# Optimization experiments

Hardware: AMD Instinct MI355X
Metric: run time of the kernel (lower is better)

Reference implementation:

```python
"""Hybrid bidirectional encoder trunk (2 layers), conditioned by adaLN, applied to two request groups with shared weights.

Inputs:
  x_prompt (BATCH, SEQ, D_MODEL), x_sample (DEC_BATCH, DEC_SEQ, D_MODEL)
  c_prompt (BATCH, D_MODEL), c_sample (DEC_BATCH, D_MODEL)   per-sequence conditioning vectors
  weights (shared by both groups)
Outputs: (y_prompt (BATCH, SEQ, D_MODEL), y_sample (DEC_BATCH, DEC_SEQ, D_MODEL))

Layer l even: [short gated conv (A) || Conformer conv module (B)] -> SwiGLU FFN
Layer l odd : [chunked spatial-gating MLP (C) || Fourier mixing (D)] -> SwiGLU FFN
Each sub-layer: x = x + gate * f(RMSNorm(x) * (1 + scale) + shift), (shift, scale, gate) from c.
"""
import jax, jax.numpy as jnp
from jax import lax

D_MODEL = 1024
BATCH = 8
SEQ = 8192
DEPTH = 2
DEC_BATCH = 2
DEC_SEQ = 16384

N_EVEN = (DEPTH + 1) // 2
N_ODD = DEPTH // 2
D_A = 512
D_B = 512
K_A = 3
K_B = 31
D_C = 768
H_C = 6
DH_C = D_C // H_C
CHUNK = 128
D_D = 256
G_D = 4
DG_D = D_D // G_D
D_FF = ((8 * D_MODEL // 3 + 255) // 256) * 256
N_MOD = 6
EPS = 1e-6


def rmsnorm(x, g):
    x32 = x.astype(jnp.float32)
    y = x32 * lax.rsqrt(jnp.mean(x32 * x32, axis=-1, keepdims=True) + EPS)
    return y.astype(x.dtype) * g


def layernorm(x, g, b):
    x32 = x.astype(jnp.float32)
    mu = jnp.mean(x32, axis=-1, keepdims=True)
    var = jnp.mean(jnp.square(x32 - mu), axis=-1, keepdims=True)
    y = (x32 - mu) * lax.rsqrt(var + EPS)
    return y.astype(x.dtype) * g + b


def depthwise_conv(x, w):
    k, ch = w.shape
    return lax.conv_general_dilated(
        x, w[:, None, :].astype(x.dtype), window_strides=(1,), padding=[(k // 2, k // 2)],
        dimension_numbers=("NWC", "WIO", "NWC"), feature_group_count=ch)


def mixer_ab(h, w_in, conv_a, conv_b_w, conv_b_b, ln_g, ln_b, w_out):
    p = h @ w_in
    a_b, a_c, a_x, b_val, b_gate = jnp.split(
        p, [D_A, 2 * D_A, 3 * D_A, 3 * D_A + D_B], axis=-1)
    y_a = a_b * depthwise_conv(a_c * a_x, conv_a)
    g = b_val * jax.nn.sigmoid(b_gate)
    z = depthwise_conv(g, conv_b_w) + conv_b_b
    y_b = jax.nn.silu(layernorm(z, ln_g, ln_b))
    return jnp.concatenate([y_a, y_b], axis=-1) @ w_out


def mixer_cd(h, w_in, ln_g, ln_b, w_s, b_s, w_out):
    bsz, s, _ = h.shape
    p = h @ w_in
    u, v, f = jnp.split(p, [D_C, 2 * D_C], axis=-1)
    v = layernorm(v, ln_g, ln_b)
    vc = v.reshape(bsz, s // CHUNK, CHUNK, H_C, DH_C)
    sv = jnp.einsum('hpq,bnqhd->bnphd', w_s, vc) + b_s.T[None, None, :, :, None]
    y_c = u * sv.reshape(bsz, s, D_C)
    fg = f.reshape(bsz, s, G_D, DG_D).astype(jnp.float32)
    y_d = jnp.fft.fftn(fg, axes=(1, 3), norm="ortho").real.astype(h.dtype).reshape(bsz, s, D_D)
    return jnp.concatenate([y_c, y_d], axis=-1) @ w_out


def swiglu(h, w_in, w_out):
    gate, up = jnp.split(h @ w_in, 2, axis=-1)
    return (jax.nn.silu(gate) * up) @ w_out


def trunk(x, c, ada_w, ada_b, mix_norm_g, ffn_norm_g,
          ab_w_in, ab_conv_a, ab_conv_b_w, ab_conv_b_b, ab_ln_g, ab_ln_b, ab_w_out,
          cd_w_in, cd_ln_g, cd_ln_b, cd_w_s, cd_b_s, cd_w_out,
          ffn_w_in, ffn_w_out, final_g):
    sc = jax.nn.silu(c)
    for l in range(DEPTH):
        mod = (sc @ ada_w[l] + ada_b[l])[:, None, :]
        sh1, sc1, g1, sh2, sc2, g2 = jnp.split(mod, N_MOD, axis=-1)
        h = rmsnorm(x, mix_norm_g[l]) * (1 + sc1) + sh1
        if l % 2 == 0:
            i = l // 2
            m = mixer_ab(h, ab_w_in[i], ab_conv_a[i], ab_conv_b_w[i], ab_conv_b_b[i],
                         ab_ln_g[i], ab_ln_b[i], ab_w_out[i])
        else:
            i = l // 2
            m = mixer_cd(h, cd_w_in[i], cd_ln_g[i], cd_ln_b[i], cd_w_s[i], cd_b_s[i], cd_w_out[i])
        x = x + g1 * m
        h = rmsnorm(x, ffn_norm_g[l]) * (1 + sc2) + sh2
        x = x + g2 * swiglu(h, ffn_w_in[l], ffn_w_out[l])
    return rmsnorm(x, final_g)


def setup_inputs(seed: int = 0) -> dict:
    key = jax.random.key(seed)
    ks = jax.random.split(key, 32)
    f32 = jnp.float32
    D = D_MODEL

    def nrm(k, shape, scale):
        return jax.random.normal(k, shape, f32) * scale

    return {
        "x_prompt": nrm(ks[0], (BATCH, SEQ, D), 1.0),
        "x_sample": nrm(ks[1], (DEC_BATCH, DEC_SEQ, D), 1.0),
        "c_prompt": nrm(ks[2], (BATCH, D), 1.0),
        "c_sample": nrm(ks[3], (DEC_BATCH, D), 1.0),
        "ada_w": nrm(ks[4], (DEPTH, D, N_MOD * D), D ** -0.5),
        "ada_b": nrm(ks[5], (DEPTH, N_MOD * D), 0.02),
        "mix_norm_g": 1.0 + nrm(ks[6], (DEPTH, D), 0.02),
        "ffn_norm_g": 1.0 + nrm(ks[7], (DEPTH, D), 0.02),
        "ab_w_in": nrm(ks[8], (N_EVEN, D, 3 * D_A + 2 * D_B), D ** -0.5),
        "ab_conv_a": nrm(ks[9], (N_EVEN, K_A, D_A), K_A ** -0.5),
        "ab_conv_b_w": nrm(ks[10], (N_EVEN, K_B, D_B), K_B ** -0.5),
        "ab_conv_b_b": nrm(ks[11], (N_EVEN, D_B), 0.02),
        "ab_ln_g": 1.0 + nrm(ks[12], (N_EVEN, D_B), 0.02),
        "ab_ln_b": nrm(ks[13], (N_EVEN, D_B), 0.02),
        "ab_w_out": nrm(ks[14], (N_EVEN, D_A + D_B, D), (D_A + D_B) ** -0.5),
        "cd_w_in": nrm(ks[15], (N_ODD, D, 2 * D_C + D_D), D ** -0.5),
        "cd_ln_g": 1.0 + nrm(ks[16], (N_ODD, D_C), 0.02),
        "cd_ln_b": nrm(ks[17], (N_ODD, D_C), 0.02),
        "cd_w_s": nrm(ks[18], (N_ODD, H_C, CHUNK, CHUNK), CHUNK ** -0.5),
        "cd_b_s": nrm(ks[19], (N_ODD, H_C, CHUNK), 0.02),
        "cd_w_out": nrm(ks[20], (N_ODD, D_C + D_D, D), (D_C + D_D) ** -0.5),
        "ffn_w_in": nrm(ks[21], (DEPTH, D, 2 * D_FF), D ** -0.5),
        "ffn_w_out": nrm(ks[22], (DEPTH, D_FF, D), D_FF ** -0.5),
        "final_g": 1.0 + nrm(ks[23], (D,), 0.02),
    }


def reference(x_prompt, x_sample, c_prompt, c_sample, ada_w, ada_b, mix_norm_g, ffn_norm_g,
              ab_w_in, ab_conv_a, ab_conv_b_w, ab_conv_b_b, ab_ln_g, ab_ln_b, ab_w_out,
              cd_w_in, cd_ln_g, cd_ln_b, cd_w_s, cd_b_s, cd_w_out,
              ffn_w_in, ffn_w_out, final_g):
    y_prompt = trunk(x_prompt, c_prompt, ada_w, ada_b, mix_norm_g, ffn_norm_g,
                     ab_w_in, ab_conv_a, ab_conv_b_w, ab_conv_b_b, ab_ln_g, ab_ln_b, ab_w_out,
                     cd_w_in, cd_ln_g, cd_ln_b, cd_w_s, cd_b_s, cd_w_out,
                     ffn_w_in, ffn_w_out, final_g)
    y_sample = trunk(x_sample, c_sample, ada_w, ada_b, mix_norm_g, ffn_norm_g,
                     ab_w_in, ab_conv_a, ab_conv_b_w, ab_conv_b_b, ab_ln_g, ab_ln_b, ab_w_out,
                     cd_w_in, cd_ln_g, cd_ln_b, cd_w_s, cd_b_s, cd_w_out,
                     ffn_w_in, ffn_w_out, final_g)
    return (y_prompt, y_sample)
```

## Files before the change

kernel.hip:

```cpp
#include <hip/hip_runtime.h>
#include <hip/hip_cooperative_groups.h>
#include <cstdio>
namespace cg = cooperative_groups;

namespace pg8 {
#define PG8_LAS __attribute__((address_space(3)))
typedef unsigned short bf16_t;
typedef short bf16x8 __attribute__((ext_vector_type(8)));
typedef float f32x4 __attribute__((ext_vector_type(4)));
typedef unsigned u32x4 __attribute__((ext_vector_type(4)));
constexpr int BM = 256, BK = 64, HALF = 128, HTB = HALF * BK * 2  , STAGE_BYTES = 8 * HTB, NXCD = 8, WGM = 8;

__host__ __device__ __forceinline__ int lds_byte(int r, int c) { const int st = (r >> 4) * 2 + (c >> 5), rr = r & 15, cc = c & 31, ob = rr * 64 + cc * 2; return st * 1024 + (ob ^ (((ob >> 9) & 1) << 5)); }
__host__ __device__ __forceinline__ void stage_rc(int b, int& R, int& C) { const int st = b / 1024, sb = b % 1024, swz = sb ^ (((sb >> 9) & 1) << 5); R = (st >> 1) * 16 + swz / 64; C = (st & 1) * 32 + (swz % 64) / 2; }
__host__ __device__ __forceinline__ int perm32(int rho) { const int n = rho >> 4, i = rho & 15; return 8 * (i >> 2) + 4 * n + (i & 3); }

struct Unit { int pm, pn; };
struct Gemm { const bf16_t* A; const bf16_t* Bt; int M, N, K; size_t bseq; };
__device__ __forceinline__ int seq_of_pm(int pm) { return pm < 256 ? (pm >> 5) : 8 + ((pm - 256) >> 6); }

struct StaticOrder {
    int nM, nN, nwg, G, c;
    __host__ __device__ void init(int M, int N, int G_, int c_) { nM = M / BM; nN = N / BM; nwg = nM * nN; G = G_; c = c_; }
    __host__ __device__ bool next(int i, Unit& u) const {
        const long L = (long)i * G + c; if (L >= nwg) return false;
        int wgid = (int)L; { const int q = nwg / NXCD, r = nwg % NXCD, xcd = wgid % NXCD, off = wgid / NXCD; wgid = (xcd < r ? xcd * (q + 1) : r * (q + 1) + (xcd - r) * q) + off; }
        const int nig = WGM * nN, gid = wgid / nig, fm = gid * WGM, gsz = (nM - fm) < WGM ? (nM - fm) : WGM;
        u.pm = fm + ((wgid % nig) % gsz); u.pn = (wgid % nig) / gsz; return true;
    }
    __device__ __forceinline__ void a_ready(const Unit&) const {}
    __device__ __forceinline__ void done(const Unit&) const {}
};
__device__ __forceinline__ unsigned cvt_pk_bf16(float lo, float hi) { unsigned r; asm volatile("v_cvt_pk_bf16_f32 %0, %1, %2" : "=v"(r) : "v"(lo), "v"(hi)); return r; }
template <class Epi, class Sched>
__device__ __forceinline__ void gemm_phase(PG8_LAS unsigned char* lds, const Gemm g, const Sched& S, const Epi& E) {
    int tid = threadIdx.x; asm volatile("" : "+v"(tid)); const int wid = __builtin_amdgcn_readfirstlane(tid >> 6), lane = tid & 63, wr = wid >> 2, wc = wid & 3, fr = lane & 15, fq = lane >> 4;
    const int K = g.K, nt = K / BK;
    unsigned voffA[2], voffB[2];
#pragma unroll
    for (int i = 0; i < 2; ++i) { int R, C; stage_rc(tid * 16 + i * 8192, R, C); const int Rb = Epi::PERM ? ((R & ~31) + perm32(R & 31)) : R;
        voffA[i] = (unsigned)(R * K + C) * 2u; voffB[i] = (unsigned)(Rb * K + C) * 2u; }
    const size_t kstep = (size_t)(BK * 2);
    const size_t hstep = (size_t)HALF * K * 2;
    const size_t tstep = 2 * hstep;
    const unsigned ldsw = (unsigned)wid * 1024u;
    const int aoff = lds_byte(wr * 64 + fr, fq * 8), boff = lds_byte(wc * 32 + fr, fq * 8);
#define PG8_SA(b, h) (((b) * 2 + (h)) * HTB)
#define PG8_SB(b, h) ((4 + (b) * 2 + (h)) * HTB)
#define PG8_STAGE(bufoff, gbase, voff) do { _Pragma("unroll") for (int _i = 0; _i < 2; ++_i) \
        __builtin_amdgcn_global_load_lds((const unsigned*)((const char*)(gbase) + (voff)[_i]), (PG8_LAS unsigned*)(lds + (bufoff) + ldsw + _i * 8192), 16, 0, 0); } while (0)
#define PG8_LDA(dst, b, h) do { _Pragma("unroll") for (int m = 0; m < 4; ++m) _Pragma("unroll") for (int k = 0; k < 2; ++k) dst[m][k] = *(const PG8_LAS bf16x8*)(lds + PG8_SA(b, h) + aoff + m * 2048 + k * 1024); } while (0)
#define PG8_LDB(dst, b, h) do { _Pragma("unroll") for (int n = 0; n < 2; ++n) _Pragma("unroll") for (int k = 0; k < 2; ++k) dst[n][k] = *(const PG8_LAS bf16x8*)(lds + PG8_SB(b, h) + boff + n * 2048 + k * 1024); } while (0)
#define PG8_MMA(ai, bj, At, Bt) do { __builtin_amdgcn_s_setprio(1); _Pragma("unroll") for (int m = 0; m < 4; ++m) _Pragma("unroll") for (int n = 0; n < 2; ++n) _Pragma("unroll") for (int k = 0; k < 2; ++k) \
        acc[ai][bj][m][n] = __builtin_amdgcn_mfma_f32_16x16x32_bf16(Bt[n][k], At[m][k], acc[ai][bj][m][n], 0, 0, 0); __builtin_amdgcn_s_setprio(0); } while (0)
#define PG8_WAIT_V(n) asm volatile("s_waitcnt vmcnt(" #n ")" ::: "memory")
#define PG8_WAIT_L(n) asm volatile("s_waitcnt lgkmcnt(" #n ")" ::: "memory")
#define PG8_BAR __builtin_amdgcn_s_barrier()
#define PG8_SCHED __builtin_amdgcn_sched_barrier(0)
    Unit cur, nxt; int ui = 0;
    if (!S.next(0, cur)) return;
    f32x4 acc[2][2][4][2];
#pragma unroll
    for (int a = 0; a < 2; ++a)
#pragma unroll
        for (int b = 0; b < 2; ++b)
#pragma unroll
            for (int m = 0; m < 4; ++m)
#pragma unroll
                for (int n = 0; n < 2; ++n) acc[a][b][m][n] = (f32x4){0.f, 0.f, 0.f, 0.f};
    bf16x8 At[4][2], B0[2][2], B1[2][2];
    const char* cA = (const char*)g.A + (size_t)cur.pm * tstep; const char* cB = (const char*)g.Bt + (size_t)cur.pn * tstep + (size_t)seq_of_pm(cur.pm) * g.bseq;
    S.a_ready(cur);
    PG8_STAGE(PG8_SB(0, 0), cB, voffB); PG8_STAGE(PG8_SA(0, 0), cA, voffA); PG8_STAGE(PG8_SB(0, 1), cB + hstep, voffB); PG8_STAGE(PG8_SA(0, 1), cA + hstep, voffA);
    if (wr == 1) PG8_BAR;
    PG8_WAIT_V(4); PG8_BAR;
    PG8_STAGE(PG8_SB(1, 0), cB + kstep, voffB); PG8_STAGE(PG8_SA(1, 0), cA + kstep, voffA); PG8_STAGE(PG8_SB(1, 1), cB + hstep + kstep, voffB);
    PG8_WAIT_V(6); PG8_BAR;
    for (;;) {
        const bool has_next = S.next(ui + 1, nxt);
        const char* nA = has_next ? (const char*)g.A + (size_t)nxt.pm * tstep : cA; const char* nB = has_next ? (const char*)g.Bt + (size_t)nxt.pn * tstep + (size_t)seq_of_pm(nxt.pm) * g.bseq : cB;
        for (int t = 0; t < nt; t += 2) {
            const bool last = (t == nt - 2);
            const char* a1 = cA + (size_t)(t + 1) * kstep;
            const char* a2 = last ? nA : cA + (size_t)(t + 2) * kstep; const char* b2 = last ? nB : cB + (size_t)(t + 2) * kstep;
            const char* a3 = a2 + kstep; const char* b3 = b2 + kstep;
            if (last && has_next) S.a_ready(nxt);
            PG8_LDB(B0, 0, 0); PG8_SCHED; PG8_LDA(At, 0, 0); PG8_STAGE(PG8_SA(1, 1), a1 + hstep, voffA);
            PG8_WAIT_L(8); PG8_BAR; PG8_WAIT_L(0); PG8_MMA(0, 0, At, B0); PG8_BAR; PG8_SCHED;
            PG8_LDB(B1, 0, 1); PG8_STAGE(PG8_SB(0, 0), b2, voffB);
            PG8_BAR; PG8_WAIT_L(0); PG8_MMA(0, 1, At, B1); PG8_BAR;
            PG8_LDA(At, 0, 1); PG8_STAGE(PG8_SA(0, 0), a2, voffA);
            PG8_BAR; PG8_WAIT_L(0); PG8_MMA(1, 0, At, B0); PG8_BAR; PG8_SCHED;
            PG8_STAGE(PG8_SB(0, 1), b2 + hstep, voffB);
            PG8_WAIT_V(6); PG8_BAR; PG8_MMA(1, 1, At, B1); PG8_BAR;
            PG8_LDB(B0, 1, 0); PG8_SCHED; PG8_LDA(At, 1, 0); PG8_STAGE(PG8_SA(0, 1), a2 + hstep, voffA);
            PG8_WAIT_L(8); PG8_BAR; PG8_WAIT_L(0); PG8_MMA(0, 0, At, B0); PG8_BAR; PG8_SCHED;
            PG8_LDB(B1, 1, 1); PG8_STAGE(PG8_SB(1, 0), b3, voffB);
            PG8_BAR; PG8_WAIT_L(0); PG8_MMA(0, 1, At, B1); PG8_BAR;
            PG8_LDA(At, 1, 1); PG8_STAGE(PG8_SA(1, 0), a3, voffA);
            PG8_BAR; PG8_WAIT_L(0); PG8_MMA(1, 0, At, B0); PG8_BAR; PG8_SCHED;
            PG8_STAGE(PG8_SB(1, 1), b3 + hstep, voffB);
            PG8_WAIT_V(6); PG8_BAR; PG8_MMA(1, 1, At, B1); PG8_BAR;
        }
        if constexpr (!Epi::AFTER_DRAIN) { E(acc, cur, wr, wc, fr, fq); S.done(cur); }
        if (!has_next) break;
#pragma unroll
        for (int a = 0; a < 2; ++a)
#pragma unroll
            for (int b = 0; b < 2; ++b)
#pragma unroll
                for (int m = 0; m < 4; ++m)
#pragma unroll
                    for (int n = 0; n < 2; ++n) acc[a][b][m][n] = (f32x4){0.f, 0.f, 0.f, 0.f};
        cur = nxt; cA = nA; cB = nB; ++ui;
    }
    PG8_WAIT_V(0);
    if (wr == 0) PG8_BAR;
    PG8_BAR;
    if constexpr (Epi::AFTER_DRAIN) { E.fused(acc, cur, wr, wc, fr, fq, lds, wid, lane); S.done(cur); }
#undef PG8_SA
#undef PG8_SB
#undef PG8_STAGE
#undef PG8_LDA
#undef PG8_LDB
#undef PG8_MMA
#undef PG8_WAIT_V
#undef PG8_WAIT_L
#undef PG8_BAR
#undef PG8_SCHED
}
}


using pg8::bf16_t; using pg8::bf16x8; using pg8::f32x4; using pg8::u32x4; using pg8::Unit;
// ... 24 lines not shown
constexpr size_t WS_END = WS_BAR + 16384;
constexpr size_t DO_U = 0;
constexpr size_t DO_WCD = DO_U + (size_t)T_TOK * 1024 * 2;
constexpr size_t DO_WF1 = DO_WCD + (size_t)10 * 2048 * 1024 * 2;
constexpr size_t DO_END = DO_WF1 + (size_t)10 * 5632 * 1024 * 2;
static_assert(DO_END <= (size_t)T_TOK * 1024 * 4, "d_out scratch overflow");

#ifndef PROBE_SYNCS
#define PROBE_SYNCS 0
#endif
#ifndef PROBE_SG
#define PROBE_SG 0
#endif
#ifndef PROBE_HOT
#define PROBE_HOT 0
#endif
#ifndef PROBE_MASK
#define PROBE_MASK 0
#endif
struct Params { const float* in[24]; float* out; unsigned char* ws; int ph_lo, ph_hi; };

__device__ __forceinline__ int tid_opaque() { int t = threadIdx.x; asm volatile("" : "+v"(t)); return t; }
__device__ __forceinline__ int seq_of(int row) { return row < T_P ? (row >> 13) : 8 + ((row - T_P) >> 14); }
__device__ __forceinline__ float bf2f(unsigned short b) { return __uint_as_float(((unsigned)b) << 16); }
__device__ __forceinline__ unsigned pk2(float lo, float hi) { return pg8::cvt_pk_bf16(lo, hi); }
__device__ __forceinline__ float sigm(float x) { return __builtin_amdgcn_rcpf(1.0f + __builtin_amdgcn_exp2f(-1.44269504f * x)); }
__device__ __forceinline__ float wave_sum(float v) {
#pragma unroll
    for (int o = 32; o >= 1; o >>= 1) v += __shfl_xor(v, o);
    return v;
}

template <int KIND> struct EpiAct {
    static constexpr bool PERM = true, AFTER_DRAIN = false;
    bf16_t* O; int ldc; const float* rowpart; const float* bias; int nbias;
    __device__ __forceinline__ void operator()(const f32x4 (&acc)[2][2][4][2], const Unit& u, int wr, int wc, int fr, int fq) const {
        asm volatile("" : "+v"(fr), "+v"(fq));
        const int row0 = u.pm * 256 + wr * 64 + fr;
        float rs[2][4]; f32x4 bv[2][2];
        if (rowpart) {
#pragma unroll
            for (int ai = 0; ai < 2; ++ai)
#pragma unroll
                for (int m = 0; m < 4; ++m) { const f32x4 pv = *(const f32x4*)(rowpart + (size_t)(row0 + ai * 128 + m * 16) * 16 + 4 * fq);
                    float ss = (pv[0] + pv[1]) + (pv[2] + pv[3]); ss += __shfl_xor(ss, 16); ss += __shfl_xor(ss, 32);
                    rs[ai][m] = __builtin_amdgcn_rsqf(ss * (1.0f / 1024.0f) + EPSV); }
            const float* bp = bias + (size_t)seq_of(u.pm * 256) * nbias + u.pn * 256 + wc * 32 + 8 * fq;
#pragma unroll
            for (int bj = 0; bj < 2; ++bj)
#pragma unroll
                for (int n = 0; n < 2; ++n) bv[bj][n] = *(const f32x4*)(bp + bj * 128 + 4 * n);
        } else {
#pragma unroll
            for (int ai = 0; ai < 2; ++ai)
#pragma unroll
                for (int m = 0; m < 4; ++m) rs[ai][m] = 1.0f;
#pragma unroll
            for (int bj = 0; bj < 2; ++bj)
#pragma unroll
                for (int n = 0; n < 2; ++n) bv[bj][n] = (f32x4){0.f, 0.f, 0.f, 0.f};
        }
        int mode, colbase;
        if (KIND == 2) { mode = 0; colbase = u.pn * 256; }
        else if (KIND == 1) { mode = 3; colbase = u.pn * 128; }
        else { if (u.pn < 2) { mode = 0; colbase = u.pn * 256; } else if (u.pn < 6) { mode = 1; colbase = 512 + (u.pn - 2) * 128; } else { mode = 2; colbase = 1024 + (u.pn - 6) * 128; } }
        const int col0 = colbase + wc * 32 + 8 * fq;
#pragma unroll
        for (int ai = 0; ai < 2; ++ai)
#pragma unroll
            for (int m = 0; m < 4; ++m) { bf16_t* rowp = O + (size_t)(row0 + ai * 128 + m * 16) * ldc + col0;
                const float sc = rs[ai][m];
                const f32x4 a0 = acc[ai][0][m][0] * sc + bv[0][0], a1 = acc[ai][0][m][1] * sc + bv[0][1], b0 = acc[ai][1][m][0] * sc + bv[1][0], b1 = acc[ai][1][m][1] * sc + bv[1][1];
                if (mode == 0) {
                    u32x4 w; w.x = pk2(a0[0], a0[1]); w.y = pk2(a0[2], a0[3]); w.z = pk2(a1[0], a1[1]); w.w = pk2(a1[2], a1[3]);
                    __builtin_nontemporal_store(w, (u32x4*)rowp);
                    w.x = pk2(b0[0], b0[1]); w.y = pk2(b0[2], b0[3]); w.z = pk2(b1[0], b1[1]); w.w = pk2(b1[2], b1[3]);
                    __builtin_nontemporal_store(w, (u32x4*)(rowp + 128));
                } else {
                    float r[8];
#pragma unroll
                    for (int j = 0; j < 4; ++j) {
                        if (mode == 1) { r[j] = a0[j] * b0[j]; r[4 + j] = a1[j] * b1[j]; }
                        else if (mode == 2) { r[j] = a0[j] * sigm(b0[j]); r[4 + j] = a1[j] * sigm(b1[j]); }
                        else { r[j] = a0[j] * sigm(a0[j]) * b0[j]; r[4 + j] = a1[j] * sigm(a1[j]) * b1[j]; } }
                    u32x4 w; w.x = pk2(r[0], r[1]); w.y = pk2(r[2], r[3]); w.z = pk2(r[4], r[5]); w.w = pk2(r[6], r[7]);
                    __builtin_nontemporal_store(w, (u32x4*)rowp); }
            }
    }
};
template <bool SRC_F32> struct EpiRes {
    static constexpr bool PERM = true, AFTER_DRAIN = false;
    const float* src0; const float* src1; bf16_t* X; const float* gate; float* rowpart;
    __device__ __forceinline__ void operator()(const f32x4 (&acc)[2][2][4][2], const Unit& u, int wr, int wc, int fr, int fq) const {
        asm volatile("" : "+v"(fr), "+v"(fq));
        const int rowl = wr * 64 + fr, col0 = u.pn * 256 + wc * 32 + 8 * fq, rbase = u.pm * 256;
        const int seq = seq_of(rbase);
        const float* gp = gate + (size_t)seq * 6144 + col0;
        f32x4 gv[2][2];
#pragma unroll
        for (int bj = 0; bj < 2; ++bj)
#pragma unroll
            for (int n = 0; n < 2; ++n) gv[bj][n] = *(const f32x4*)(gp + bj * 128 + 4 * n);
        bf16_t* xb = X + (size_t)rbase * 1024 + col0;
        const float* sb = (rbase < T_P) ? src0 + (size_t)rbase * 1024 + col0 : src1 + (size_t)(rbase - T_P) * 1024 + col0;
#pragma unroll
        for (int ai = 0; ai < 2; ++ai) {
            f32x4 sv[4][2][2];
            if (SRC_F32) {
#pragma unroll
                for (int m = 0; m < 4; ++m)
#pragma unroll
                    for (int bj = 0; bj < 2; ++bj)
#pragma unroll
                        for (int n = 0; n < 2; ++n) sv[m][bj][n] = *(const f32x4*)(sb + (size_t)(rowl + ai * 128 + m * 16) * 1024 + bj * 128 + 4 * n);
            } else {
                u32x4 raw[4][2];
#pragma unroll
                for (int m = 0; m < 4; ++m)
#pragma unroll
                    for (int bj = 0; bj < 2; ++bj) raw[m][bj] = *(const u32x4*)(xb + (size_t)(rowl + ai * 128 + m * 16) * 1024 + bj * 128);
#pragma unroll
                for (int m = 0; m < 4; ++m)
#pragma unroll
                    for (int bj = 0; bj < 2; ++bj) { const u32x4 r = raw[m][bj];
// ... 168 lines not shown
    for (int row = blockIdx.x * 8 + wave; row < T_TOK; row += 2 * nw) {
        u32x4 v[2][2]; f32x4 pp[2][4];
#pragma unroll
        for (int r = 0; r < 2; ++r) { const int rr = (row + r * nw < T_TOK) ? row + r * nw : row;
#pragma unroll
            for (int i = 0; i < 2; ++i) v[r][i] = *(const u32x4*)(X + (size_t)rr * 1024 + i * 512 + lane * 8);
#pragma unroll
            for (int i = 0; i < 4; ++i) pp[r][i] = *(const f32x4*)(rowpart + (size_t)rr * 16 + i * 4); }
#pragma unroll
        for (int r = 0; r < 2; ++r) { const int rr = row + r * nw; if (rr >= T_TOK) break;
            float ss = 0.f;
#pragma unroll
            for (int i = 0; i < 4; ++i) ss += (pp[r][i][0] + pp[r][i][1]) + (pp[r][i][2] + pp[r][i][3]);
            const float rstd = __builtin_amdgcn_rsqf(ss * (1.0f / 1024.0f) + EPSV);
            float* xp = out + (size_t)rr * 1024;
#pragma unroll
            for (int i = 0; i < 2; ++i) { const u32x4 q = v[r][i];
                const f32x4 a = (f32x4){__uint_as_float(q.x << 16), __uint_as_float(q.x & 0xffff0000u), __uint_as_float(q.y << 16), __uint_as_float(q.y & 0xffff0000u)};
                const f32x4 b = (f32x4){__uint_as_float(q.z << 16), __uint_as_float(q.z & 0xffff0000u), __uint_as_float(q.w << 16), __uint_as_float(q.w & 0xffff0000u)};
                *(f32x4*)(xp + i * 512 + lane * 8) = a * rstd * gv[2 * i]; *(f32x4*)(xp + i * 512 + lane * 8 + 4) = b * rstd * gv[2 * i + 1]; } }
    }
}
__device__ __forceinline__ void tile_store_scaled(const float* tile, bf16_t* __restrict__ dst, size_t seqstride, const float* __restrict__ avec, int n0, int k0) {
    const int tid = threadIdx.x, n = tid >> 3, k8 = (tid & 7) * 8;
    float f[8];
#pragma unroll
    for (int i = 0; i < 8; ++i) f[i] = tile[(k8 + i) * 65 + n];
#pragma unroll 2
    for (int sq = 0; sq < 10; ++sq) { const f32x4 a0 = *(const f32x4*)(avec + (size_t)sq * 6144 + k0 + k8), a1 = *(const f32x4*)(avec + (size_t)sq * 6144 + k0 + k8 + 4);
        u32x4 w; w.x = pk2(f[0] * a0[0], f[1] * a0[1]); w.y = pk2(f[2] * a0[2], f[3] * a0[3]); w.z = pk2(f[4] * a1[0], f[5] * a1[1]); w.w = pk2(f[6] * a1[2], f[7] * a1[3]);
        *(u32x4*)(dst + (size_t)sq * seqstride + (size_t)(n0 + n) * 1024 + k0 + k8) = w; }
}
__device__ void phase_wscaled(const Params& p, unsigned char* smem) {
    const int tid = tid_opaque(), G = gridDim.x, bid = blockIdx.x;
    const float* mod = (const float*)(p.ws + WS_MOD);
    float* tile = (float*)smem;
    float* trig = tile + 64 * 65;
    float* ft = trig + 128;
    if (tid < 64) { const float rev = (float)tid * (1.0f / 64.0f); trig[tid] = __builtin_amdgcn_cosf(rev); trig[64 + tid] = __builtin_amdgcn_sinf(rev); }
    __syncthreads();
    for (int id = bid; id < 3264; id += G) {
        const float* src; int ld, c0, k0, n0; bf16_t* dst; size_t sstr; const float* avec; bool fold = false; int fg = 0;
        if (id < 1408) { const int kt = id & 15, nt = id >> 4; src = p.in[21]; ld = 5632; k0 = kt * 64; n0 = nt * 64; c0 = map_ffn(n0); dst = (bf16_t*)(p.ws + WS_WF0); sstr = (size_t)5632 * 1024; avec = mod + 4 * 1024; }
        else if (id < 1792) { const int i2 = id - 1408, kt = i2 & 15, nt = i2 >> 4; src = p.in[15]; ld = 1792; k0 = kt * 64; n0 = nt * 64; c0 = n0; dst = (bf16_t*)((unsigned char*)p.out + DO_WCD); sstr = (size_t)2048 * 1024; avec = mod + 61440 + 1 * 1024; }
        else if (id < 1856) { const int i2 = id - 1792, kt = i2 & 15; fg = i2 >> 4; src = p.in[15]; ld = 1792; k0 = kt * 64; n0 = 0; c0 = 1536 + 64 * fg; dst = (bf16_t*)((unsigned char*)p.out + DO_WCD); sstr = (size_t)2048 * 1024; avec = mod + 61440 + 1 * 1024; fold = true; }
        else { const int i2 = id - 1856, kt = i2 & 15, nt = i2 >> 4; src = p.in[21] + (size_t)1024 * 5632; ld = 5632; k0 = kt * 64; n0 = nt * 64; c0 = map_ffn(n0); dst = (bf16_t*)((unsigned char*)p.out + DO_WF1); sstr = (size_t)5632 * 1024; avec = mod + 61440 + 4 * 1024; }
        tile_load(src, ld, c0, k0, tile);
        __syncthreads();
        if (!fold) tile_store_scaled(tile, dst, sstr, avec, n0, k0);
        else {
            const int np = tid >> 2, part = np >> 6, k2 = np & 63, kq = tid & 3;
            const float* tr = trig + part * 64;
            float a[16];
#pragma unroll
            for (int i = 0; i < 16; ++i) a[i] = 0.f;
            for (int n2 = 0; n2 < 64; ++n2) { const float t = tr[(k2 * n2) & 63];
#pragma unroll
                for (int i = 0; i < 16; ++i) a[i] = fmaf(tile[(kq * 16 + i) * 65 + n2], t, a[i]); }
#pragma unroll
            for (int i = 0; i < 16; ++i) ft[part * 64 * 65 + (kq * 16 + i) * 65 + k2] = a[i];
            __syncthreads();
            tile_store_scaled(ft, dst, sstr, avec, 1536 + fg * 64, k0);
            tile_store_scaled(ft + 64 * 65, dst, sstr, avec, 1536 + 256 + fg * 64, k0);
        }
        __syncthreads();
    }
}
__device__ void phase_bias(const Params& p, unsigned char* smem) {
    const int tid = tid_opaque(), lane = tid & 63, wave = tid >> 6, nw = gridDim.x * 8;
    float* sh = (float*)smem;
    const float* mod = (const float*)(p.ws + WS_MOD);
    float* biasb = (float*)(p.ws + WS_BIAS);
#pragma unroll 1
    for (int c = 0; c < 3; ++c) {
        const int N = (c == 1) ? 2048 : 5632;
        const float* shp = mod + (size_t)(c == 0 ? 0 : 1) * 61440 + (c == 1 ? 0 : 3) * 1024;
        const bf16_t* Bt = c == 0 ? (const bf16_t*)(p.ws + WS_WFFN_IN) : c == 1 ? (const bf16_t*)(p.ws + WS_WCD_IN) : (const bf16_t*)(p.ws + WS_WFFN_IN) + (size_t)5632 * 1024;
        float* bo = biasb + (c == 0 ? 0 : c == 1 ? 56320 : 56320 + 20480);
        __syncthreads();
        for (int i = tid; i < 10240; i += 512) sh[i] = shp[(size_t)(i >> 10) * 6144 + (i & 1023)];
        __syncthreads();
        for (int n = blockIdx.x * 8 + wave; n < N; n += nw) {
            const u32x4 w0 = *(const u32x4*)(Bt + (size_t)n * 1024 + lane * 16), w1 = *(const u32x4*)(Bt + (size_t)n * 1024 + lane * 16 + 8);
            float wf[16];
#pragma unroll
            for (int e = 0; e < 4; ++e) { wf[2 * e] = __uint_as_float(w0[e] << 16); wf[2 * e + 1] = __uint_as_float(w0[e] & 0xffff0000u); wf[8 + 2 * e] = __uint_as_float(w1[e] << 16); wf[8 + 2 * e + 1] = __uint_as_float(w1[e] & 0xffff0000u); }
            float my = 0.f;
#pragma unroll
            for (int sq = 0; sq < 10; ++sq) { float d = 0.f;
#pragma unroll
                for (int q = 0; q < 4; ++q) { const f32x4 b = *(const f32x4*)(sh + sq * 1024 + lane * 16 + q * 4); d += wf[q * 4] * b[0] + wf[q * 4 + 1] * b[1] + wf[q * 4 + 2] * b[2] + wf[q * 4 + 3] * b[3]; }
                d = wave_sum(d); if (lane == sq) my = d; }
            if (lane < 10) bo[(size_t)lane * N + n] = my;
        }
    }
    __syncthreads();
}

__device__ void phase_conv(const Params& p, unsigned char* smem) {
    const int tid = tid_opaque(), lane = tid & 63, wave = tid >> 6;
    const bf16_t* P0 = (const bf16_t*)(p.ws + WS_P);
    bf16_t* U = (bf16_t*)((unsigned char*)p.out + DO_U);
    bf16_t* gt = (bf16_t*)smem;
    float* zt = (float*)(smem + 94 * 1024);
    const float* wa = p.in[9];
    const float* wb = p.in[10];
    float w[31];
#pragma unroll
    for (int k = 0; k < 31; ++k) w[k] = wb[k * 512 + tid];
    const float bias = p.in[11][tid];
    float lg[8], lb[8];
#pragma unroll
    for (int i = 0; i < 8; ++i) { lg[i] = p.in[12][lane * 8 + i]; lb[i] = p.in[13][lane * 8 + i]; }
    for (int tile = blockIdx.x; tile < T_TOK / 64; tile += gridDim.x) {
        const int t0 = tile * 64, seq = seq_of(t0);
        const int s0 = seq < 8 ? seq * 8192 : T_P + (seq - 8) * 16384, s1 = s0 + (seq < 8 ? 8192 : 16384);
        for (int i = tid; i < 94 * 64; i += 512) { const int r = i >> 6, ch = i & 63, tok = t0 - 15 + r;
            u32x4 v = (u32x4){0u, 0u, 0u, 0u};
            if (tok >= s0 && tok < s1) v = *(const u32x4*)(P0 + (size_t)tok * 1536 + 1024 + ch * 8);
            *(u32x4*)(gt + r * 512 + ch * 8) = v; }
#pragma unroll 4
        for (int j = 0; j < 8; ++j) { const int i = tid + 512 * j, t = i >> 6, ch = i & 63, tok = t0 + t, c0 = ch * 8;
            const bf16_t* rp = P0 + (size_t)tok * 1536;
            const u32x4 ab = *(const u32x4*)(rp + c0), x0 = *(const u32x4*)(rp + 512 + c0);
            u32x4 xm = (u32x4){0u, 0u, 0u, 0u}, xp = (u32x4){0u, 0u, 0u, 0u};
            if (tok - 1 >= s0) xm = *(const u32x4*)(rp - 1536 + 512 + c0);
            if (tok + 1 < s1) xp = *(const u32x4*)(rp + 1536 + 512 + c0);
            const f32x4 w0a = *(const f32x4*)(wa + c0), w0b = *(const f32x4*)(wa + c0 + 4), w1a = *(const f32x4*)(wa + 512 + c0), w1b = *(const f32x4*)(wa + 512 + c0 + 4),
                        w2a = *(const f32x4*)(wa + 1024 + c0), w2b = *(const f32x4*)(wa + 1024 + c0 + 4);
            float r[8];
#pragma unroll
            for (int e = 0; e < 8; ++e) { const unsigned sh = (e & 1) * 16; const int q = e >> 1;
                const float fab = __uint_as_float((ab[q] >> sh) << 16), f0 = __uint_as_float((x0[q] >> sh) << 16), fm = __uint_as_float((xm[q] >> sh) << 16), fp = __uint_as_float((xp[q] >> sh) << 16);
                const float k0 = e < 4 ? w0a[e & 3] : w0b[e & 3], k1 = e < 4 ? w1a[e & 3] : w1b[e & 3], k2 = e < 4 ? w2a[e & 3] : w2b[e & 3];
                r[e] = fab * (k0 * fm + k1 * f0 + k2 * fp); }
            u32x4 o; o.x = pk2(r[0], r[1]); o.y = pk2(r[2], r[3]); o.z = pk2(r[4], r[5]); o.w = pk2(r[6], r[7]);
            *(u32x4*)(U + (size_t)tok * 1024 + c0) = o; }
        __syncthreads();
#pragma unroll 1
        for (int grp = 0; grp < 4; ++grp) {
            float g[46];
#pragma unroll
            for (int i = 0; i < 46; ++i) g[i] = bf2f(gt[(grp * 16 + i) * 512 + tid]);
#pragma unroll
            for (int t = 0; t < 16; ++t) { float a = bias;
#pragma unroll
                for (int k = 0; k < 31; ++k) a = fmaf(w[k], g[t + k], a);
                zt[t * 512 + tid] = a; }
            __syncthreads();
#pragma unroll
            for (int tt = 0; tt < 2; ++tt) { const int t = wave * 2 + tt;
                const f32x4 z0 = *(const f32x4*)(zt + t * 512 + lane * 8), z1 = *(const f32x4*)(zt + t * 512 + lane * 8 + 4);
                float s = (z0[0] + z0[1]) + (z0[2] + z0[3]) + (z1[0] + z1[1]) + (z1[2] + z1[3]);
                s = wave_sum(s); const float mu = s * (1.0f / 512.0f);
                const f32x4 d0 = z0 - mu, d1 = z1 - mu;
                float q = d0[0] * d0[0] + d0[1] * d0[1] + d0[2] * d0[2] + d0[3] * d0[3] + d1[0] * d1[0] + d1[1] * d1[1] + d1[2] * d1[2] + d1[3] * d1[3];
                q = wave_sum(q); const float rstd = __builtin_amdgcn_rsqf(q * (1.0f / 512.0f) + EPSV);
                float r[8];
#pragma unroll
                for (int e = 0; e < 8; ++e) { const float d = e < 4 ? d0[e & 3] : d1[e & 3]; const float y = d * rstd * lg[e] + lb[e]; r[e] = y * sigm(y); }
                u32x4 o; o.x = pk2(r[0], r[1]); o.y = pk2(r[2], r[3]); o.z = pk2(r[4], r[5]); o.w = pk2(r[6], r[7]);
                *(u32x4*)(U + (size_t)(t0 + grp * 16 + t) * 1024 + 512 + lane * 8) = o; }
            __syncthreads();
        }
    }
}

__device__ void phase_sg(const Params& p, unsigned char* smem) {
    const int tid = tid_opaque(), lane = tid & 63, wave = tid >> 6, fr = lane & 15, fq = lane >> 4;
    const bf16_t* P1 = (const bf16_t*)(p.ws + WS_P);
    bf16_t* U = (bf16_t*)((unsigned char*)p.out + DO_U);
    const bf16_t* Wsb = (const bf16_t*)(p.ws + WS_WS);
    float* st = (float*)smem;
    bf16_t* vnT = (bf16_t*)(smem + 1024);
    constexpr int PITCH = 136;
    const int pp = wave * 16 + fr;
#define SG_LOAD(h_, WF, UU, BS, VA) do { \
        _Pragma("unroll") for (int kk = 0; kk < 4; ++kk) WF[kk] = *(const bf16x8*)(Wsb + (size_t)((h_) * 128 + pp) * 128 + kk * 32 + fq * 8); \
        _Pragma("unroll") for (int mt = 0; mt < 8; ++mt) UU[mt] = *(const u32x2*)(P1 + (size_t)(t0 + pp) * 2048 + (h_) * 128 + mt * 16 + 4 * fq); \
        BS = p.in[19][(h_) * 128 + pp]; \
        _Pragma("unroll") for (int j = 0; j < 4; ++j) { const int item = tid + 512 * j, q = item & 127, dc = item >> 7; VA[j] = *(const u32x4*)(P1 + (size_t)(t0 + q) * 2048 + 768 + (h_) * 128 + dc * 8); } \
    } while (0)
    for (int chunk = blockIdx.x; chunk < T_TOK / 128; chunk += gridDim.x) {
        const int t0 = chunk * 128;
        bf16x8 wfN[4]; u32x2 uuN[8]; float bsN; u32x4 vaN[4];
        SG_LOAD(0, wfN, uuN, bsN, vaN);
#pragma unroll 1
        for (int half = 0; half < 2; ++half) {
            u32x4 av[8], bv[8];
#pragma unroll
            for (int tt = 0; tt < 8; ++tt) { const int q = wave * 16 + half * 8 + tt; const bf16_t* vp = P1 + (size_t)(t0 + q) * 2048 + 768;
                av[tt] = *(const u32x4*)(vp + lane * 8); bv[tt] = (u32x4){0u, 0u, 0u, 0u}; if (lane < 32) bv[tt] = *(const u32x4*)(vp + 512 + lane * 8); }
#pragma unroll
            for (int tt = 0; tt < 8; ++tt) { const int q = wave * 16 + half * 8 + tt; const u32x4 a = av[tt], b = bv[tt];
                float s = 0.f, ss = 0.f;
#pragma unroll
                for (int e = 0; e < 4; ++e) { const float x0 = __uint_as_float(a[e] << 16), x1 = __uint_as_float(a[e] & 0xffff0000u), y0 = __uint_as_float(b[e] << 16), y1 = __uint_as_float(b[e] & 0xffff0000u);
                    s += (x0 + x1) + (y0 + y1); ss += (x0 * x0 + x1 * x1) + (y0 * y0 + y1 * y1); }
// ... 306 lines not shown
```

Baseline: 6.069 ms.

## Prefetch conv tiles in registers, simplify weight scaling, add cache-policy knobs

The conv phase now prefetches the next tile's gated input into registers while the current tile is computed. The short-conv branch's loads are moved into each group so they overlap the long-conv work. The weight-scaling phase drops its transposing tile load/store and Fourier-fold path in favour of a flat, streamed multiply of the pre-laid-out weights by the modulation vectors. The GEMM staging macro also gains a cache-policy aux argument, which is zero by default. The register prefetch raises VGPR pressure, and the removed fold and transpose logic assumes the weights are already in the required layout elsewhere.

```diff
diff --git a/kernel.hip b/kernel.hip
--- a/kernel.hip
+++ b/kernel.hip
@@ -47,8 +47,8 @@
     const int aoff = lds_byte(wr * 64 + fr, fq * 8), boff = lds_byte(wc * 32 + fr, fq * 8);
 #define PG8_SA(b, h) (((b) * 2 + (h)) * HTB)
 #define PG8_SB(b, h) ((4 + (b) * 2 + (h)) * HTB)
-#define PG8_STAGE(bufoff, gbase, voff) do { _Pragma("unroll") for (int _i = 0; _i < 2; ++_i) \
-        __builtin_amdgcn_global_load_lds((const unsigned*)((const char*)(gbase) + (voff)[_i]), (PG8_LAS unsigned*)(lds + (bufoff) + ldsw + _i * 8192), 16, 0, 0); } while (0)
+#define PG8_STAGE(bufoff, gbase, voff, AUX) do { _Pragma("unroll") for (int _i = 0; _i < 2; ++_i) \
+        __builtin_amdgcn_global_load_lds((const unsigned*)((const char*)(gbase) + (voff)[_i]), (PG8_LAS unsigned*)(lds + (bufoff) + ldsw + _i * 8192), 16, 0, AUX); } while (0)
 #define PG8_LDA(dst, b, h) do { _Pragma("unroll") for (int m = 0; m < 4; ++m) _Pragma("unroll") for (int k = 0; k < 2; ++k) dst[m][k] = *(const PG8_LAS bf16x8*)(lds + PG8_SA(b, h) + aoff + m * 2048 + k * 1024); } while (0)
 #define PG8_LDB(dst, b, h) do { _Pragma("unroll") for (int n = 0; n < 2; ++n) _Pragma("unroll") for (int k = 0; k < 2; ++k) dst[n][k] = *(const PG8_LAS bf16x8*)(lds + PG8_SB(b, h) + boff + n * 2048 + k * 1024); } while (0)
 #define PG8_MMA(ai, bj, At, Bt) do { __builtin_amdgcn_s_setprio(1); _Pragma("unroll") for (int m = 0; m < 4; ++m) _Pragma("unroll") for (int n = 0; n < 2; ++n) _Pragma("unroll") for (int k = 0; k < 2; ++k) \
@@ -71,10 +71,10 @@
     bf16x8 At[4][2], B0[2][2], B1[2][2];
     const char* cA = (const char*)g.A + (size_t)cur.pm * tstep; const char* cB = (const char*)g.Bt + (size_t)cur.pn * tstep + (size_t)seq_of_pm(cur.pm) * g.bseq;
     S.a_ready(cur);
-    PG8_STAGE(PG8_SB(0, 0), cB, voffB); PG8_STAGE(PG8_SA(0, 0), cA, voffA); PG8_STAGE(PG8_SB(0, 1), cB + hstep, voffB); PG8_STAGE(PG8_SA(0, 1), cA + hstep, voffA);
+    PG8_STAGE(PG8_SB(0, 0), cB, voffB, Epi::B_AUX); PG8_STAGE(PG8_SA(0, 0), cA, voffA, Epi::A_AUX); PG8_STAGE(PG8_SB(0, 1), cB + hstep, voffB, Epi::B_AUX); PG8_STAGE(PG8_SA(0, 1), cA + hstep, voffA, Epi::A_AUX);
     if (wr == 1) PG8_BAR;
     PG8_WAIT_V(4); PG8_BAR;
-    PG8_STAGE(PG8_SB(1, 0), cB + kstep, voffB); PG8_STAGE(PG8_SA(1, 0), cA + kstep, voffA); PG8_STAGE(PG8_SB(1, 1), cB + hstep + kstep, voffB);
+    PG8_STAGE(PG8_SB(1, 0), cB + kstep, voffB, Epi::B_AUX); PG8_STAGE(PG8_SA(1, 0), cA + kstep, voffA, Epi::A_AUX); PG8_STAGE(PG8_SB(1, 1), cB + hstep + kstep, voffB, Epi::B_AUX);
     PG8_WAIT_V(6); PG8_BAR;
     for (;;) {
         const bool has_next = S.next(ui + 1, nxt);
@@ -85,21 +85,21 @@
             const char* a2 = last ? nA : cA + (size_t)(t + 2) * kstep; const char* b2 = last ? nB : cB + (size_t)(t + 2) * kstep;
             const char* a3 = a2 + kstep; const char* b3 = b2 + kstep;
             if (last && has_next) S.a_ready(nxt);
-            PG8_LDB(B0, 0, 0); PG8_SCHED; PG8_LDA(At, 0, 0); PG8_STAGE(PG8_SA(1, 1), a1 + hstep, voffA);
+            PG8_LDB(B0, 0, 0); PG8_SCHED; PG8_LDA(At, 0, 0); PG8_STAGE(PG8_SA(1, 1), a1 + hstep, voffA, Epi::A_AUX);
             PG8_WAIT_L(8); PG8_BAR; PG8_WAIT_L(0); PG8_MMA(0, 0, At, B0); PG8_BAR; PG8_SCHED;
-            PG8_LDB(B1, 0, 1); PG8_STAGE(PG8_SB(0, 0), b2, voffB);
+            PG8_LDB(B1, 0, 1); PG8_STAGE(PG8_SB(0, 0), b2, voffB, Epi::B_AUX);
             PG8_BAR; PG8_WAIT_L(0); PG8_MMA(0, 1, At, B1); PG8_BAR;
-            PG8_LDA(At, 0, 1); PG8_STAGE(PG8_SA(0, 0), a2, voffA);
+            PG8_LDA(At, 0, 1); PG8_STAGE(PG8_SA(0, 0), a2, voffA, Epi::A_AUX);
             PG8_BAR; PG8_WAIT_L(0); PG8_MMA(1, 0, At, B0); PG8_BAR; PG8_SCHED;
-            PG8_STAGE(PG8_SB(0, 1), b2 + hstep, voffB);
+            PG8_STAGE(PG8_SB(0, 1), b2 + hstep, voffB, Epi::B_AUX);
             PG8_WAIT_V(6); PG8_BAR; PG8_MMA(1, 1, At, B1); PG8_BAR;
-            PG8_LDB(B0, 1, 0); PG8_SCHED; PG8_LDA(At, 1, 0); PG8_STAGE(PG8_SA(0, 1), a2 + hstep, voffA);
+            PG8_LDB(B0, 1, 0); PG8_SCHED; PG8_LDA(At, 1, 0); PG8_STAGE(PG8_SA(0, 1), a2 + hstep, voffA, Epi::A_AUX);
             PG8_WAIT_L(8); PG8_BAR; PG8_WAIT_L(0); PG8_MMA(0, 0, At, B0); PG8_BAR; PG8_SCHED;
-            PG8_LDB(B1, 1, 1); PG8_STAGE(PG8_SB(1, 0), b3, voffB);
+            PG8_LDB(B1, 1, 1); PG8_STAGE(PG8_SB(1, 0), b3, voffB, Epi::B_AUX);
             PG8_BAR; PG8_WAIT_L(0); PG8_MMA(0, 1, At, B1); PG8_BAR;
-            PG8_LDA(At, 1, 1); PG8_STAGE(PG8_SA(1, 0), a3, voffA);
+            PG8_LDA(At, 1, 1); PG8_STAGE(PG8_SA(1, 0), a3, voffA, Epi::A_AUX);
             PG8_BAR; PG8_WAIT_L(0); PG8_MMA(1, 0, At, B0); PG8_BAR; PG8_SCHED;
-            PG8_STAGE(PG8_SB(1, 1), b3 + hstep, voffB);
+            PG8_STAGE(PG8_SB(1, 1), b3 + hstep, voffB, Epi::B_AUX);
             PG8_WAIT_V(6); PG8_BAR; PG8_MMA(1, 1, At, B1); PG8_BAR;
         }
         if constexpr (!Epi::AFTER_DRAIN) { E(acc, cur, wr, wc, fr, fq); S.done(cur); }
@@ -190,7 +190,7 @@
 }
 
 template <int KIND> struct EpiAct {
-    static constexpr bool PERM = true, AFTER_DRAIN = false;
+    static constexpr bool PERM = true, AFTER_DRAIN = false; static constexpr int A_AUX = 0, B_AUX = 0;
     bf16_t* O; int ldc; const float* rowpart; const float* bias; int nbias;
     __device__ __forceinline__ void operator()(const f32x4 (&acc)[2][2][4][2], const Unit& u, int wr, int wc, int fr, int fq) const {
         asm volatile("" : "+v"(fr), "+v"(fq));
@@ -246,8 +246,11 @@
             }
     }
 };
+#ifndef RES_A_AUX
+#define RES_A_AUX 0
+#endif
 template <bool SRC_F32> struct EpiRes {
-    static constexpr bool PERM = true, AFTER_DRAIN = false;
+    static constexpr bool PERM = true, AFTER_DRAIN = false; static constexpr int A_AUX = RES_A_AUX, B_AUX = 0;
     const float* src0; const float* src1; bf16_t* X; const float* gate; float* rowpart;
     __device__ __forceinline__ void operator()(const f32x4 (&acc)[2][2][4][2], const Unit& u, int wr, int wc, int fr, int fq) const {
         asm volatile("" : "+v"(fr), "+v"(fq));
@@ -482,39 +485,33 @@
         *(u32x4*)(dst + (size_t)sq * seqstride + (size_t)(n0 + n) * 1024 + k0 + k8) = w; }
 }
 __device__ void phase_wscaled(const Params& p, unsigned char* smem) {
-    const int tid = tid_opaque(), G = gridDim.x, bid = blockIdx.x;
+    const int tid = tid_opaque();
     const float* mod = (const float*)(p.ws + WS_MOD);
-    float* tile = (float*)smem;
-    float* trig = tile + 64 * 65;
-    float* ft = trig + 128;
-    if (tid < 64) { const float rev = (float)tid * (1.0f / 64.0f); trig[tid] = __builtin_amdgcn_cosf(rev); trig[64 + tid] = __builtin_amdgcn_sinf(rev); }
+    float* av = (float*)smem;
+#pragma unroll 1
+    for (int c = 0; c < 3; ++c) {
+        const int N = (c == 1) ? 2048 : 5632;
+        const float* avec = c == 0 ? mod + 4 * 1024 : c == 1 ? mod + 61440 + 1 * 1024 : mod + 61440 + 4 * 1024;
+        const bf16_t* Bt = c == 0 ? (const bf16_t*)(p.ws + WS_WFFN_IN) : c == 1 ? (const bf16_t*)(p.ws + WS_WCD_IN) : (const bf16_t*)(p.ws + WS_WFFN_IN) + (size_t)5632 * 1024;
+        bf16_t* dst = c == 0 ? (bf16_t*)(p.ws + WS_WF0) : c == 1 ? (bf16_t*)((unsigned char*)p.out + DO_WCD) : (bf16_t*)((unsigned char*)p.out + DO_WF1);
+        const size_t sstr = (size_t)N * 1024;
+        __syncthreads();
+        for (int i = tid; i < 10240; i += 512) av[i] = avec[(size_t)(i >> 10) * 6144 + (i & 1023)];
+        __syncthreads();
+        const int nchunk = N * 128;
+        for (int ch = blockIdx.x * 512 + tid; ch < nchunk; ch += gridDim.x * 512) {
+            const int k8 = (ch & 127) * 8;
+            const u32x4 wv = *(const u32x4*)(Bt + (size_t)ch * 8);
+            float f[8];
+#pragma unroll
+            for (int e = 0; e < 4; ++e) { f[2 * e] = __uint_as_float(wv[e] << 16); f[2 * e + 1] = __uint_as_float(wv[e] & 0xffff0000u); }
+#pragma unroll
+            for (int sq = 0; sq < 10; ++sq) { const f32x4 a0 = *(const f32x4*)(av + sq * 1024 + k8), a1 = *(const f32x4*)(av + sq * 1024 + k8 + 4);
+                u32x4 w; w.x = pk2(f[0] * a0[0], f[1] * a0[1]); w.y = pk2(f[2] * a0[2], f[3] * a0[3]); w.z = pk2(f[4] * a1[0], f[5] * a1[1]); w.w = pk2(f[6] * a1[2], f[7] * a1[3]);
+                *(u32x4*)(dst + (size_t)sq * sstr + (size_t)ch * 8) = w; }
+        }
+    }
     __syncthreads();
-    for (int id = bid; id < 3264; id += G) {
-        const float* src; int ld, c0, k0, n0; bf16_t* dst; size_t sstr; const float* avec; bool fold = false; int fg = 0;
-        if (id < 1408) { const int kt = id & 15, nt = id >> 4; src = p.in[21]; ld = 5632; k0 = kt * 64; n0 = nt * 64; c0 = map_ffn(n0); dst = (bf16_t*)(p.ws + WS_WF0); sstr = (size_t)5632 * 1024; avec = mod + 4 * 1024; }
-        else if (id < 1792) { const int i2 = id - 1408, kt = i2 & 15, nt = i2 >> 4; src = p.in[15]; ld = 1792; k0 = kt * 64; n0 = nt * 64; c0 = n0; dst = (bf16_t*)((unsigned char*)p.out + DO_WCD); sstr = (size_t)2048 * 1024; avec = mod + 61440 + 1 * 1024; }
-        else if (id < 1856) { const int i2 = id - 1792, kt = i2 & 15; fg = i2 >> 4; src = p.in[15]; ld = 1792; k0 = kt * 64; n0 = 0; c0 = 1536 + 64 * fg; dst = (bf16_t*)((unsigned char*)p.out + DO_WCD); sstr = (size_t)2048 * 1024; avec = mod + 61440 + 1 * 1024; fold = true; }
-        else { const int i2 = id - 1856, kt = i2 & 15, nt = i2 >> 4; src = p.in[21] + (size_t)1024 * 5632; ld = 5632; k0 = kt * 64; n0 = nt * 64; c0 = map_ffn(n0); dst = (bf16_t*)((unsigned char*)p.out + DO_WF1); sstr = (size_t)5632 * 1024; avec = mod + 61440 + 4 * 1024; }
-        tile_load(src, ld, c0, k0, tile);
-        __syncthreads();
-        if (!fold) tile_store_scaled(tile, dst, sstr, avec, n0, k0);
-        else {
-            const int np = tid >> 2, part = np >> 6, k2 = np & 63, kq = tid & 3;
-            const float* tr = trig + part * 64;
-            float a[16];
-#pragma unroll
-            for (int i = 0; i < 16; ++i) a[i] = 0.f;
-            for (int n2 = 0; n2 < 64; ++n2) { const float t = tr[(k2 * n2) & 63];
-#pragma unroll
-                for (int i = 0; i < 16; ++i) a[i] = fmaf(tile[(kq * 16 + i) * 65 + n2], t, a[i]); }
-#pragma unroll
-            for (int i = 0; i < 16; ++i) ft[part * 64 * 65 + (kq * 16 + i) * 65 + k2] = a[i];
-            __syncthreads();
-            tile_store_scaled(ft, dst, sstr, avec, 1536 + fg * 64, k0);
-            tile_store_scaled(ft + 64 * 65, dst, sstr, avec, 1536 + 256 + fg * 64, k0);
-        }
-        __syncthreads();
-    }
 }
 __device__ void phase_bias(const Params& p, unsigned char* smem) {
     const int tid = tid_opaque(), lane = tid & 63, wave = tid >> 6, nw = gridDim.x * 8;
@@ -562,33 +559,31 @@
     float lg[8], lb[8];
 #pragma unroll
     for (int i = 0; i < 8; ++i) { lg[i] = p.in[12][lane * 8 + i]; lb[i] = p.in[13][lane * 8 + i]; }
-    for (int tile = blockIdx.x; tile < T_TOK / 64; tile += gridDim.x) {
+    const int ntiles = T_TOK / 64;
+#define CONV_STAGE_LOAD(tile_, SG) do { const int t0_ = (tile_) * 64, seq_ = seq_of(t0_); \
+        const int s0_ = seq_ < 8 ? seq_ * 8192 : T_P + (seq_ - 8) * 16384, s1_ = s0_ + (seq_ < 8 ? 8192 : 16384); \
+        _Pragma("unroll") for (int j = 0; j < 12; ++j) { const int i = tid + 512 * j, r = i >> 6, ch = i & 63, tok = t0_ - 15 + r; \
+            SG[j] = (u32x4){0u, 0u, 0u, 0u}; \
+            if (i < 94 * 64 && tok >= s0_ && tok < s1_) SG[j] = *(const u32x4*)(P0 + (size_t)tok * 1536 + 1024 + ch * 8); } } while (0)
+    u32x4 sg[12];
+    if ((int)blockIdx.x < ntiles) CONV_STAGE_LOAD((int)blockIdx.x, sg);
+    for (int tile = blockIdx.x; tile < ntiles; tile += gridDim.x) {
         const int t0 = tile * 64, seq = seq_of(t0);
         const int s0 = seq < 8 ? seq * 8192 : T_P + (seq - 8) * 16384, s1 = s0 + (seq < 8 ? 8192 : 16384);
-        for (int i = tid; i < 94 * 64; i += 512) { const int r = i >> 6, ch = i & 63, tok = t0 - 15 + r;
-            u32x4 v = (u32x4){0u, 0u, 0u, 0u};
-            if (tok >= s0 && tok < s1) v = *(const u32x4*)(P0 + (size_t)tok * 1536 + 1024 + ch * 8);
-            *(u32x4*)(gt + r * 512 + ch * 8) = v; }
-#pragma unroll 4
-        for (int j = 0; j < 8; ++j) { const int i = tid + 512 * j, t = i >> 6, ch = i & 63, tok = t0 + t, c0 = ch * 8;
-            const bf16_t* rp = P0 + (size_t)tok * 1536;
-            const u32x4 ab = *(const u32x4*)(rp + c0), x0 = *(const u32x4*)(rp + 512 + c0);
-            u32x4 xm = (u32x4){0u, 0u, 0u, 0u}, xp = (u32x4){0u, 0u, 0u, 0u};
-            if (tok - 1 >= s0) xm = *(const u32x4*)(rp - 1536 + 512 + c0);
-            if (tok + 1 < s1) xp = *(const u32x4*)(rp + 1536 + 512 + c0);
-            const f32x4 w0a = *(const f32x4*)(wa + c0), w0b = *(const f32x4*)(wa + c0 + 4), w1a = *(const f32x4*)(wa + 512 + c0), w1b = *(const f32x4*)(wa + 512 + c0 + 4),
-                        w2a = *(const f32x4*)(wa + 1024 + c0), w2b = *(const f32x4*)(wa + 1024 + c0 + 4);
-            float r[8];
-#pragma unroll
-            for (int e = 0; e < 8; ++e) { const unsigned sh = (e & 1) * 16; const int q = e >> 1;
-                const float fab = __uint_as_float((ab[q] >> sh) << 16), f0 = __uint_as_float((x0[q] >> sh) << 16), fm = __uint_as_float((xm[q] >> sh) << 16), fp = __uint_as_float((xp[q] >> sh) << 16);
-                const float k0 = e < 4 ? w0a[e & 3] : w0b[e & 3], k1 = e < 4 ? w1a[e & 3] : w1b[e & 3], k2 = e < 4 ? w2a[e & 3] : w2b[e & 3];
-                r[e] = fab * (k0 * fm + k1 * f0 + k2 * fp); }
-            u32x4 o; o.x = pk2(r[0], r[1]); o.y = pk2(r[2], r[3]); o.z = pk2(r[4], r[5]); o.w = pk2(r[6], r[7]);
-            *(u32x4*)(U + (size_t)tok * 1024 + c0) = o; }
-        __syncthreads();
+#pragma unroll
+        for (int j = 0; j < 12; ++j) { const int i = tid + 512 * j, r = i >> 6, ch = i & 63; if (i < 94 * 64) *(u32x4*)(gt + r * 512 + ch * 8) = sg[j]; }
+        __syncthreads();
+        if (tile + (int)gridDim.x < ntiles) CONV_STAGE_LOAD(tile + (int)gridDim.x, sg);
 #pragma unroll 1
         for (int grp = 0; grp < 4; ++grp) {
+            u32x4 yab[2], yx0[2], yxm[2], yxp[2];
+#pragma unroll
+            for (int j = 0; j < 2; ++j) { const int i = tid + 512 * j, t = grp * 16 + (i >> 6), ch = i & 63, tok = t0 + t, c0 = ch * 8;
+                const bf16_t* rp = P0 + (size_t)tok * 1536;
+                yab[j] = *(const u32x4*)(rp + c0); yx0[j] = *(const u32x4*)(rp + 512 + c0);
+                yxm[j] = (u32x4){0u, 0u, 0u, 0u}; yxp[j] = (u32x4){0u, 0u, 0u, 0u};
+                if (tok - 1 >= s0) yxm[j] = *(const u32x4*)(rp - 1536 + 512 + c0);
+                if (tok + 1 < s1) yxp[j] = *(const u32x4*)(rp + 1536 + 512 + c0); }
             float g[46];
 #pragma unroll
             for (int i = 0; i < 46; ++i) g[i] = bf2f(gt[(grp * 16 + i) * 512 + tid]);
@@ -611,9 +606,23 @@
                 for (int e = 0; e < 8; ++e) { const float d = e < 4 ? d0[e & 3] : d1[e & 3]; const float y = d * rstd * lg[e] + lb[e]; r[e] = y * sigm(y); }
                 u32x4 o; o.x = pk2(r[0], r[1]); o.y = pk2(r[2], r[3]); o.z = pk2(r[4], r[5]); o.w = pk2(r[6], r[7]);
                 *(u32x4*)(U + (size_t)(t0 + grp * 16 + t) * 1024 + 512 + lane * 8) = o; }
+#pragma unroll
+            for (int j = 0; j < 2; ++j) { const int i = tid + 512 * j, t = grp * 16 + (i >> 6), ch = i & 63, tok = t0 + t, c0 = ch * 8;
+                const u32x4 ab = yab[j], x0 = yx0[j], xm = yxm[j], xp = yxp[j];
+                const f32x4 w0a = *(const f32x4*)(wa + c0), w0b = *(const f32x4*)(wa + c0 + 4), w1a = *(const f32x4*)(wa + 512 + c0), w1b = *(const f32x4*)(wa + 512 + c0 + 4),
+                            w2a = *(const f32x4*)(wa + 1024 + c0), w2b = *(const f32x4*)(wa + 1024 + c0 + 4);
+                float r[8];
+#pragma unroll
+                for (int e = 0; e < 8; ++e) { const unsigned sh = (e & 1) * 16; const int q = e >> 1;
+                    const float fab = __uint_as_float((ab[q] >> sh) << 16), f0 = __uint_as_float((x0[q] >> sh) << 16), fm = __uint_as_float((xm[q] >> sh) << 16), fp = __uint_as_float((xp[q] >> sh) << 16);
+                    const float k0 = e < 4 ? w0a[e & 3] : w0b[e & 3], k1 = e < 4 ? w1a[e & 3] : w1b[e & 3], k2 = e < 4 ? w2a[e & 3] : w2b[e & 3];
+                    r[e] = fab * (k0 * fm + k1 * f0 + k2 * fp); }
+                u32x4 o; o.x = pk2(r[0], r[1]); o.y = pk2(r[2], r[3]); o.z = pk2(r[4], r[5]); o.w = pk2(r[6], r[7]);
+                *(u32x4*)(U + (size_t)tok * 1024 + c0) = o; }
             __syncthreads();
         }
     }
+#undef CONV_STAGE_LOAD
 }
 
 __device__ void phase_sg(const Params& p, unsigned char* smem) {
```

New measurement: 6.032 ms. No clear change (-0.6%).
